# Performance work log

Measured on AMD Instinct MI355X. Metric: run time of the kernel, lower is better.

## Reference

```python
"""Hybrid autoregressive decoder trunk: 4 post-norm (DeepNorm) layers.

Each layer: macaron half-step SwiGLU FFN -> token mixing -> macaron half-step SwiGLU FFN,
with x <- LayerNorm(alpha * x + sublayer(x)) around every sub-layer.
Even layers: one combined input projection feeding two parallel head groups,
  (A) DSA-style sparse attention (lightweight indexer, top-k key selection, gathered keys) and
  (B) differential attention (two softmax maps per head, learned lambda);
  head outputs are concatenated into one output projection.
Odd layers: Conformer convolution module (pointwise+GLU, causal depthwise conv width 31,
  LayerNorm over channels, swish, pointwise).
A T5-style learned relative-position bias (32 log-spaced buckets per head, one table shared
by all layers) is added to the softmax logits of mixers A and B.

Input  x: (BATCH, SEQ, D_MODEL) float32
Output  : (BATCH, SEQ, D_MODEL)
"""
import math
import jax, jax.numpy as jnp
from jax import lax
import numpy as np

D_MODEL = 1024
BATCH = 2
SEQ = 8192
DEPTH = 4

HA = 8
DA = 64
HI = 8
DI = 64
TOPK_MAX = 256
HB = 4
DB = 64
CONV_W = 31
D_FF = 2816
NUM_BUCKETS = 32
MAX_DISTANCE = 128
QBLK = 128
ALPHA = (2 * DEPTH) ** 0.25
BETA = (8 * DEPTH) ** -0.25
LN_EPS = 1e-5
SPLITS = (HA * DA, HA * DA, HA * DA, HI * DI, DI, HI, HB * 2 * DB, HB * 2 * DB, HB * 2 * DB)
P_MIX = sum(SPLITS)


def layer_norm(x, g, b):
    xf = x.astype(jnp.float32)
    mu = jnp.mean(xf, axis=-1, keepdims=True)
    var = jnp.mean(jnp.square(xf - mu), axis=-1, keepdims=True)
    y = (xf - mu) * lax.rsqrt(var + LN_EPS)
    return (y * g.astype(jnp.float32) + b.astype(jnp.float32)).astype(x.dtype)


def rms_norm(x, g):
    xf = x.astype(jnp.float32)
    y = xf * lax.rsqrt(jnp.mean(jnp.square(xf), axis=-1, keepdims=True) + LN_EPS)
    return (y * g.astype(jnp.float32)).astype(x.dtype)


def swiglu_ffn(x, w_in, w_out):
    a, u = jnp.split(x @ w_in, 2, axis=-1)
    return (jax.nn.silu(a) * u) @ w_out


def t5_bucket(n):
    n = jnp.maximum(n, 0)
    max_exact = NUM_BUCKETS // 2
    nf = jnp.maximum(n, 1).astype(jnp.float32)
    large = max_exact + (jnp.log(nf / max_exact) / math.log(MAX_DISTANCE / max_exact)
                         * (NUM_BUCKETS - max_exact)).astype(jnp.int32)
    large = jnp.minimum(large, NUM_BUCKETS - 1)
    return jnp.where(n < max_exact, n, large)


def dsa_attention(q, k, v, iq, ik, iw, rel_bias):
    B, S = q.shape[0], q.shape[1]
    top_k = min(TOPK_MAX, S // 4)
    n_blocks = S // QBLK
    key_pos = jnp.arange(S)

    def block(i):
        t0 = i * QBLK
        qb = lax.dynamic_slice_in_dim(q, t0, QBLK, axis=1)
        iqb = lax.dynamic_slice_in_dim(iq, t0, QBLK, axis=1)
        iwb = lax.dynamic_slice_in_dim(iw, t0, QBLK, axis=1)
        qpos = t0 + jnp.arange(QBLK)
        causal = key_pos[None, :] <= qpos[:, None]
        idx_logits = jnp.einsum('bqhd,bsd->bqhs', iqb, ik) * (DI ** -0.5)
        score = jnp.einsum('bqh,bqhs->bqs', iwb, jax.nn.relu(idx_logits))
        score = jnp.where(causal[None], score.astype(jnp.float32), -jnp.inf)
        _, sel = lax.top_k(score, top_k)
        valid = sel <= qpos[None, :, None]
        k_sel = jax.vmap(lambda kk, ss: kk[ss])(k, sel)
        v_sel = jax.vmap(lambda vv, ss: vv[ss])(v, sel)
        logits = jnp.einsum('bqhd,bqkhd->bhqk', qb, k_sel).astype(jnp.float32) * (DA ** -0.5)
        bias = rel_bias[t5_bucket(qpos[None, :, None] - sel)]
        logits = logits + jnp.transpose(bias, (0, 3, 1, 2)).astype(jnp.float32)
        logits = jnp.where(valid[:, None], logits, -jnp.inf)
        p = jax.nn.softmax(logits, axis=-1).astype(v.dtype)
        return jnp.einsum('bhqk,bqkhd->bqhd', p, v_sel)

    out = lax.map(block, jnp.arange(n_blocks))
    return jnp.transpose(out, (1, 0, 2, 3, 4)).reshape(B, S, HA, DA)


def diff_attention(q, k, v, lam_full, rel_bias):
    B, S = q.shape[0], q.shape[1]
    n_blocks = S // QBLK
    key_pos = jnp.arange(S)

    def block(i):
        t0 = i * QBLK
        qb = lax.dynamic_slice_in_dim(q, t0, QBLK, axis=1)
        qpos = t0 + jnp.arange(QBLK)
        causal = key_pos[None, :] <= qpos[:, None]
        logits = jnp.einsum('bqhmd,bshmd->bhmqs', qb, k).astype(jnp.float32) * (DB ** -0.5)
        bias = rel_bias[t5_bucket(qpos[:, None] - key_pos[None, :])]
        logits = logits + jnp.transpose(bias, (2, 0, 1))[None, :, None].astype(jnp.float32)
        logits = jnp.where(causal[None, None, None], logits, -jnp.inf)
        p = jax.nn.softmax(logits, axis=-1)
        attn = (p[:, :, 0] - lam_full * p[:, :, 1]).astype(v.dtype)
        return jnp.einsum('bhqs,bshe->bqhe', attn, v)

    out = lax.map(block, jnp.arange(n_blocks))
    return jnp.transpose(out, (1, 0, 2, 3, 4)).reshape(B, S, HB, 2 * DB)


def attention_mixer(x, w_in, ik_g, ik_b, lam, subln_g, w_out, rel_bias, layer_idx):
    B, S, _ = x.shape
    h = x @ w_in
    qa, ka, va, iq, ik, iw, qb, kb, vb = jnp.split(h, np.cumsum(SPLITS)[:-1].tolist(), axis=-1)
    ik = layer_norm(ik, ik_g, ik_b)
    iw = iw * (HI ** -0.5)
    o_a = dsa_attention(qa.reshape(B, S, HA, DA), ka.reshape(B, S, HA, DA), va.reshape(B, S, HA, DA),
                        iq.reshape(B, S, HI, DI), ik, iw, rel_bias[:, :HA])
    lam_init = 0.8 - 0.6 * math.exp(-0.3 * layer_idx)
    lamf = lam.astype(jnp.float32)
    lam_full = jnp.exp(jnp.sum(lamf[0] * lamf[1])) - jnp.exp(jnp.sum(lamf[2] * lamf[3])) + lam_init
    o_b = diff_attention(qb.reshape(B, S, HB, 2, DB), kb.reshape(B, S, HB, 2, DB),
                         vb.reshape(B, S, HB, 2 * DB), lam_full, rel_bias[:, HA:])
    o_b = rms_norm(o_b, subln_g) * (1.0 - lam_init)
    o = jnp.concatenate([o_a.reshape(B, S, HA * DA), o_b.reshape(B, S, HB * 2 * DB)], axis=-1)
    return o @ w_out


def conv_module(x, w_in, dw, dw_b, g, b, w_out):
    h = x @ w_in
    a, gate = jnp.split(h, 2, axis=-1)
    h = a * jax.nn.sigmoid(gate)
    h = lax.conv_general_dilated(h, dw[:, None, :].astype(h.dtype), window_strides=(1,),
                                 padding=[(CONV_W - 1, 0)],
                                 dimension_numbers=('NWC', 'WIO', 'NWC'),
                                 feature_group_count=D_MODEL) + dw_b
    h = jax.nn.silu(layer_norm(h, g, b))
    return h @ w_out


def setup_inputs(seed: int = 0) -> dict:
    key = jax.random.key(seed)
    ks = jax.random.split(key, 24)
    n_even = (DEPTH + 1) // 2
    n_odd = DEPTH // 2
    D = D_MODEL
    f32 = jnp.float32
    nrm = lambda k, shape, s: (jax.random.normal(k, shape, f32) * s)
    return {
        "x": nrm(ks[0], (BATCH, SEQ, D), 1.0),
        "ffn_in": nrm(ks[1], (DEPTH, 2, D, 2 * D_FF), D ** -0.5),
        "ffn_out": nrm(ks[2], (DEPTH, 2, D_FF, D), BETA * D_FF ** -0.5),
        "ln_g": 1.0 + nrm(ks[3], (DEPTH, 3, D), 0.02),
        "ln_b": nrm(ks[4], (DEPTH, 3, D), 0.02),
        "rel_bias": nrm(ks[5], (NUM_BUCKETS, HA + HB), 0.5),
        "mix_w_in": nrm(ks[6], (n_even, D, P_MIX), D ** -0.5),
        "idx_k_g": 1.0 + nrm(ks[7], (n_even, DI), 0.02),
        "idx_k_b": nrm(ks[8], (n_even, DI), 0.02),
        "diff_lambda": nrm(ks[9], (n_even, 4, DB), 0.1),
        "diff_subln_g": 1.0 + nrm(ks[10], (n_even, 2 * DB), 0.02),
        "mix_w_out": nrm(ks[11], (n_even, D, D), BETA * D ** -0.5),
        "conv_w_in": nrm(ks[12], (n_odd, D, 2 * D), D ** -0.5),
        "conv_dw": nrm(ks[13], (n_odd, CONV_W, D), CONV_W ** -0.5),
        "conv_dw_b": nrm(ks[14], (n_odd, D), 0.02),
        "conv_ln_g": 1.0 + nrm(ks[15], (n_odd, D), 0.02),
        "conv_ln_b": nrm(ks[16], (n_odd, D), 0.02),
        "conv_w_out": nrm(ks[17], (n_odd, D, D), BETA * D ** -0.5),
    }


def reference(x, ffn_in, ffn_out, ln_g, ln_b, rel_bias, mix_w_in, idx_k_g, idx_k_b,
              diff_lambda, diff_subln_g, mix_w_out, conv_w_in, conv_dw, conv_dw_b,
              conv_ln_g, conv_ln_b, conv_w_out):
    for l in range(DEPTH):
        j = l // 2
        x = layer_norm(ALPHA * x + 0.5 * swiglu_ffn(x, ffn_in[l, 0], ffn_out[l, 0]), ln_g[l, 0], ln_b[l, 0])
        if l % 2 == 0:
            m = attention_mixer(x, mix_w_in[j], idx_k_g[j], idx_k_b[j], diff_lambda[j],
                                diff_subln_g[j], mix_w_out[j], rel_bias, l)
        else:
            m = conv_module(x, conv_w_in[j], conv_dw[j], conv_dw_b[j], conv_ln_g[j],
                            conv_ln_b[j], conv_w_out[j])
        x = layer_norm(ALPHA * x + m, ln_g[l, 1], ln_b[l, 1])
        x = layer_norm(ALPHA * x + 0.5 * swiglu_ffn(x, ffn_in[l, 1], ffn_out[l, 1]), ln_g[l, 2], ln_b[l, 2])
    return x
```

## Files before the change

### kernel.hip

```cpp
#include <hip/hip_runtime.h>
#include <hip/hip_cooperative_groups.h>
#include <cstdio>
#include <cstdint>
#include <cmath>
namespace cg = cooperative_groups;
namespace pg8 {
#define PG8_LAS __attribute__((address_space(3)))
typedef unsigned short bf16_t;
typedef short bf16x8 __attribute__((ext_vector_type(8)));
typedef float f32x4 __attribute__((ext_vector_type(4)));
typedef unsigned u32x4 __attribute__((ext_vector_type(4)));
constexpr int BM = 256, BK = 64, HALF = 128, HTB = HALF * BK * 2  , STAGE_BYTES = 8 * HTB, NXCD = 8, WGM = 8;

__host__ __device__ __forceinline__ int lds_byte(int r, int c) { const int st = (r >> 4) * 2 + (c >> 5), rr = r & 15, cc = c & 31, ob = rr * 64 + cc * 2; return st * 1024 + (ob ^ (((ob >> 9) & 1) << 5)); }
__host__ __device__ __forceinline__ void stage_rc(int b, int& R, int& C) { const int st = b / 1024, sb = b % 1024, swz = sb ^ (((sb >> 9) & 1) << 5); R = (st >> 1) * 16 + swz / 64; C = (st & 1) * 32 + (swz % 64) / 2; }
__host__ __device__ __forceinline__ int perm32(int rho) { const int n = rho >> 4, i = rho & 15; return 8 * (i >> 2) + 4 * n + (i & 3); }

struct Unit { int pm, pn; };
struct Gemm { const bf16_t* A; const bf16_t* Bt; int M, N, K; };

struct StaticOrder {
    int nM, nN, nwg, G, c;
    __host__ __device__ void init(int M, int N, int G_, int c_) { nM = M / BM; nN = N / BM; nwg = nM * nN; G = G_; c = c_; }
    __host__ __device__ bool next(int i, Unit& u) const {
// ... 39 lines not shown
                for (int n = 0; n < 2; ++n)
#pragma unroll
                    for (int e = 0; e < 4; ++e) { const float a = acc[ai][0][m][n][e], b = acc[ai][1][m][n][e];
                        const float s = sigmoidf_fast(mode ? b : a); r[4 * n + e] = mode ? a * s : a * s * b; }
                u32x4 w; w.x = cvt_pk_bf16(r[0], r[1]); w.y = cvt_pk_bf16(r[2], r[3]); w.z = cvt_pk_bf16(r[4], r[5]); w.w = cvt_pk_bf16(r[6], r[7]);
                *(u32x4*)rowp = w; }
    }
};
struct EpiRes {
    static constexpr bool PERM = false, AFTER_DRAIN = false;
    const float* base; float* out; int ldc; float alpha, scale;
    __device__ __forceinline__ void operator()(const f32x4 (&acc)[2][2][4][2], const Unit& u, int wr, int wc, int fr, int fq) const {
        const int col0 = u.pn * BM + wc * 32 + 4 * fq;
#pragma unroll
        for (int ai = 0; ai < 2; ++ai)
#pragma unroll
            for (int m = 0; m < 4; ++m) { const int r = u.pm * BM + ai * HALF + wr * 64 + m * 16 + fr; const size_t off = (size_t)r * ldc + col0;
#pragma unroll
                for (int bj = 0; bj < 2; ++bj)
#pragma unroll
                    for (int n = 0; n < 2; ++n) { const f32x4 bs = *(const f32x4*)(base + off + bj * HALF + n * 16);
                        *(f32x4*)(out + off + bj * HALF + n * 16) = bs * alpha + acc[ai][bj][m][n] * scale; } }
    }
};
template <class Epi, class Sched, bool ALIGN_EPI = false, bool SP2 = false>
__device__ __forceinline__ void gemm_phase(PG8_LAS unsigned char* lds, const Gemm g, const Sched& S, const Epi& E) {
    int tid_ = threadIdx.x; asm volatile("" : "+v"(tid_));
    const int tid = tid_, wid = __builtin_amdgcn_readfirstlane(tid >> 6), lane = tid & 63, wr = wid >> 2, wc = wid & 3, fr = lane & 15, fq = lane >> 4;
    const int K = g.K, nt = K / BK;
    unsigned voffA[2], voffB[2];
#pragma unroll
    for (int i = 0; i < 2; ++i) { int R, C; stage_rc(tid * 16 + i * 8192, R, C); const int Rb = Epi::PERM ? ((R & ~31) + perm32(R & 31)) : R;
        voffA[i] = (unsigned)(R * K + C) * 2u; voffB[i] = (unsigned)(Rb * K + C) * 2u; }
    const size_t kstep = (size_t)(BK * 2);
    const size_t hstep = (size_t)HALF * K * 2;
    const size_t tstep = 2 * hstep;
    const unsigned ldsw = (unsigned)wid * 1024u;
    const int aoff = lds_byte(wr * 64 + fr, fq * 8), boff = lds_byte(wc * 32 + fr, fq * 8);
#define PG8_SA(b, h) (((b) * 2 + (h)) * HTB)
#define PG8_SB(b, h) ((4 + (b) * 2 + (h)) * HTB)
#define PG8_STAGE(bufoff, gbase, voff) do { _Pragma("unroll") for (int _i = 0; _i < 2; ++_i) \
        __builtin_amdgcn_global_load_lds((const unsigned*)((const char*)(gbase) + (voff)[_i]), (PG8_LAS unsigned*)(lds + (bufoff) + ldsw + _i * 8192), 16, 0, 0); } while (0)
#define PG8_LDA(dst, b, h) do { _Pragma("unroll") for (int m = 0; m < 4; ++m) _Pragma("unroll") for (int k = 0; k < 2; ++k) dst[m][k] = *(const PG8_LAS bf16x8*)(lds + PG8_SA(b, h) + aoff + m * 2048 + k * 1024); } while (0)
#define PG8_LDB(dst, b, h) do { _Pragma("unroll") for (int n = 0; n < 2; ++n) _Pragma("unroll") for (int k = 0; k < 2; ++k) dst[n][k] = *(const PG8_LAS bf16x8*)(lds + PG8_SB(b, h) + boff + n * 2048 + k * 1024); } while (0)
#define PG8_MMA(ai, bj, At, Bt) do { __builtin_amdgcn_s_setprio(1); _Pragma("unroll") for (int m = 0; m < 4; ++m) _Pragma("unroll") for (int n = 0; n < 2; ++n) _Pragma("unroll") for (int k = 0; k < 2; ++k) \
        acc[ai][bj][m][n] = __builtin_amdgcn_mfma_f32_16x16x32_bf16(Bt[n][k], At[m][k], acc[ai][bj][m][n], 0, 0, 0); __builtin_amdgcn_s_setprio(0); } while (0)
#define PG8_WAIT_V(n) asm volatile("s_waitcnt vmcnt(" #n ")" ::: "memory")
#define PG8_WAIT_L(n) asm volatile("s_waitcnt lgkmcnt(" #n ")" ::: "memory")
#define PG8_BAR __builtin_amdgcn_s_barrier()
#define PG8_SCHED __builtin_amdgcn_sched_barrier(0)
    Unit cur, nxt; int ui = 0;
    if (!S.next(0, cur)) return;
    f32x4 acc[2][2][4][2];
#pragma unroll
    for (int a = 0; a < 2; ++a)
#pragma unroll
        for (int b = 0; b < 2; ++b)
#pragma unroll
            for (int m = 0; m < 4; ++m)
#pragma unroll
                for (int n = 0; n < 2; ++n) acc[a][b][m][n] = (f32x4){0.f, 0.f, 0.f, 0.f};
    bf16x8 At[4][2], B0[2][2], B1[2][2];
    const char* cA = (const char*)g.A + (size_t)cur.pm * tstep; const char* cB = (const char*)g.Bt + (size_t)cur.pn * tstep;
    S.a_ready(cur);
    if constexpr (SP2) {
        PG8_STAGE(PG8_SB(0, 0), cB, voffB); PG8_STAGE(PG8_SB(0, 1), cB + hstep, voffB); PG8_STAGE(PG8_SA(0, 0), cA, voffA); PG8_STAGE(PG8_SA(0, 1), cA + hstep, voffA);
        if (wr == 1) PG8_BAR;
        PG8_WAIT_V(2); PG8_BAR;
        PG8_STAGE(PG8_SB(1, 0), cB + kstep, voffB); PG8_STAGE(PG8_SA(1, 0), cA + kstep, voffA); PG8_STAGE(PG8_SB(1, 1), cB + hstep + kstep, voffB);
        PG8_WAIT_V(6); PG8_BAR;
    } else {
        PG8_STAGE(PG8_SB(0, 0), cB, voffB); PG8_STAGE(PG8_SA(0, 0), cA, voffA); PG8_STAGE(PG8_SB(0, 1), cB + hstep, voffB); PG8_STAGE(PG8_SA(0, 1), cA + hstep, voffA);
        if (wr == 1) PG8_BAR;
        PG8_WAIT_V(4); PG8_BAR;
        PG8_STAGE(PG8_SB(1, 0), cB + kstep, voffB); PG8_STAGE(PG8_SA(1, 0), cA + kstep, voffA); PG8_STAGE(PG8_SB(1, 1), cB + hstep + kstep, voffB);
        PG8_WAIT_V(6); PG8_BAR;
    }
    for (;;) {
        const bool has_next = S.next(ui + 1, nxt);
        const char* nA = has_next ? (const char*)g.A + (size_t)nxt.pm * tstep : cA; const char* nB = has_next ? (const char*)g.Bt + (size_t)nxt.pn * tstep : cB;
        for (int t = 0; t < nt; t += 2) {
            const bool last = (t == nt - 2);
            const char* a1 = cA + (size_t)(t + 1) * kstep;
            const char* a2 = last ? nA : cA + (size_t)(t + 2) * kstep; const char* b2 = last ? nB : cB + (size_t)(t + 2) * kstep;
            const char* a3 = a2 + kstep; const char* b3 = b2 + kstep;
            if (last && has_next) S.a_ready(nxt);
            if constexpr (SP2) {
            PG8_LDB(B0, 0, 0); PG8_LDB(B1, 0, 1); PG8_SCHED; PG8_LDA(At, 0, 0); PG8_STAGE(PG8_SA(1, 1), a1 + hstep, voffA);
            PG8_WAIT_V(8); PG8_WAIT_L(0); PG8_BAR; PG8_MMA(0, 0, At, B0); PG8_MMA(0, 1, At, B1); PG8_BAR; PG8_SCHED;
            PG8_LDA(At, 0, 1); PG8_STAGE(PG8_SB(0, 0), b2, voffB); PG8_STAGE(PG8_SB(0, 1), b2 + hstep, voffB); PG8_STAGE(PG8_SA(0, 0), a2, voffA);
            PG8_WAIT_V(8); PG8_WAIT_L(0); PG8_BAR; PG8_MMA(1, 0, At, B0); PG8_MMA(1, 1, At, B1); PG8_BAR; PG8_SCHED;
            PG8_LDB(B0, 1, 0); PG8_LDB(B1, 1, 1); PG8_SCHED; PG8_LDA(At, 1, 0); PG8_STAGE(PG8_SA(0, 1), a2 + hstep, voffA);
            PG8_WAIT_V(8); PG8_WAIT_L(0); PG8_BAR; PG8_MMA(0, 0, At, B0); PG8_MMA(0, 1, At, B1); PG8_BAR; PG8_SCHED;
            PG8_LDA(At, 1, 1); PG8_STAGE(PG8_SB(1, 0), b3, voffB); PG8_STAGE(PG8_SB(1, 1), b3 + hstep, voffB); PG8_STAGE(PG8_SA(1, 0), a3, voffA);
            PG8_WAIT_V(8); PG8_WAIT_L(0); PG8_BAR; PG8_MMA(1, 0, At, B0); PG8_MMA(1, 1, At, B1); PG8_BAR; PG8_SCHED;
            } else {
            PG8_LDB(B0, 0, 0); PG8_SCHED; PG8_LDA(At, 0, 0); PG8_STAGE(PG8_SA(1, 1), a1 + hstep, voffA);
            PG8_WAIT_L(8); PG8_BAR; PG8_WAIT_L(0); PG8_MMA(0, 0, At, B0); PG8_BAR; PG8_SCHED;
            PG8_LDB(B1, 0, 1); PG8_STAGE(PG8_SB(0, 0), b2, voffB);
            PG8_BAR; PG8_WAIT_L(0); PG8_MMA(0, 1, At, B1); PG8_BAR;
            PG8_LDA(At, 0, 1); PG8_STAGE(PG8_SA(0, 0), a2, voffA);
            PG8_BAR; PG8_WAIT_L(0); PG8_MMA(1, 0, At, B0); PG8_BAR; PG8_SCHED;
            PG8_STAGE(PG8_SB(0, 1), b2 + hstep, voffB);
            PG8_WAIT_V(6); PG8_BAR; PG8_MMA(1, 1, At, B1); PG8_BAR;
            PG8_LDB(B0, 1, 0); PG8_SCHED; PG8_LDA(At, 1, 0); PG8_STAGE(PG8_SA(0, 1), a2 + hstep, voffA);
            PG8_WAIT_L(8); PG8_BAR; PG8_WAIT_L(0); PG8_MMA(0, 0, At, B0); PG8_BAR; PG8_SCHED;
            PG8_LDB(B1, 1, 1); PG8_STAGE(PG8_SB(1, 0), b3, voffB);
            PG8_BAR; PG8_WAIT_L(0); PG8_MMA(0, 1, At, B1); PG8_BAR;
            PG8_LDA(At, 1, 1); PG8_STAGE(PG8_SA(1, 0), a3, voffA);
            PG8_BAR; PG8_WAIT_L(0); PG8_MMA(1, 0, At, B0); PG8_BAR; PG8_SCHED;
            PG8_STAGE(PG8_SB(1, 1), b3 + hstep, voffB);
            PG8_WAIT_V(6); PG8_BAR; PG8_MMA(1, 1, At, B1); PG8_BAR;
            }
        }
        if constexpr (ALIGN_EPI) { if (wr == 0) PG8_BAR; }
        if constexpr (!Epi::AFTER_DRAIN) { E(acc, cur, wr, wc, fr, fq); S.done(cur); }
        if (!has_next) break;
#pragma unroll
        for (int a = 0; a < 2; ++a)
#pragma unroll
            for (int b = 0; b < 2; ++b)
#pragma unroll
                for (int m = 0; m < 4; ++m)
#pragma unroll
                    for (int n = 0; n < 2; ++n) acc[a][b][m][n] = (f32x4){0.f, 0.f, 0.f, 0.f};
        cur = nxt; cA = nA; cB = nB; ++ui;
        if constexpr (ALIGN_EPI) { if (wr == 1) PG8_BAR; }
    }
    PG8_WAIT_V(0);
    if constexpr (!ALIGN_EPI) { if (wr == 0) PG8_BAR; }
    PG8_BAR;
    if constexpr (Epi::AFTER_DRAIN) { E.fused(acc, cur, wr, wc, fr, fq, lds, wid, lane); S.done(cur); }
#undef PG8_SA
#undef PG8_SB
#undef PG8_STAGE
#undef PG8_LDA
#undef PG8_LDB
#undef PG8_MMA
#undef PG8_WAIT_V
#undef PG8_WAIT_L
#undef PG8_BAR
#undef PG8_SCHED
}
}
#ifndef DUP_DIFF
#define DUP_DIFF 1
#endif
#ifndef DUP_DSA
#define DUP_DSA 1
#endif
#ifndef DUP_ATTB
#define DUP_ATTB 1
#endif
#ifndef EN_MASK
#define EN_MASK 0xffff
#endif
#define EN_PRO ((EN_MASK) & 1)
#define EN_GEMM1 ((EN_MASK) & 2)
#define EN_GEMM2 ((EN_MASK) & 4)
#define EN_GEMM3 ((EN_MASK) & 8)
#define EN_LN ((EN_MASK) & 16)
#define EN_IKLN ((EN_MASK) & 32)
#define EN_CONV ((EN_MASK) & 64)
#define EN_DIFF ((EN_MASK) & 128)
#define EN_DSA ((EN_MASK) & 256)
constexpr int SEQ = 8192, NB = 2, MTOK = NB * SEQ, DM = 1024, DFF = 2816, DEPTH = 4;
constexpr int PW = 3840;
constexpr int COL_QA = 0, COL_KA = 512, COL_VA = 1024, COL_IQ = 1536, COL_QB = 2048, COL_KB = 2560, COL_VB = 3072, COL_IK = 3584, COL_IW = 3648;
constexpr int PMIX = 3656;
constexpr float LN_EPS = 1e-5f;
constexpr float ALPHA = 1.6817928305074290f;
constexpr float LOG2E = 1.4426950408889634f;
constexpr int NTHREADS = 512, NWAVES = 8;
constexpr size_t MiB = 1u << 20;
constexpr size_t WS_WFI = 0, SZ_WFI = 11 * MiB;
constexpr size_t WS_WFO = 88 * MiB, SZ_WFO = 5632 * 1024;
constexpr size_t WS_WMI = 132 * MiB, SZ_WMI = (size_t)PW * 1024 * 2;
constexpr size_t WS_WMO = 147 * MiB, SZ_WMO = 2 * MiB;
constexpr size_t WS_WCI = 151 * MiB, SZ_WCI = 4 * MiB;
constexpr size_t WS_WCO = 159 * MiB, SZ_WCO = 2 * MiB;
constexpr size_t WS_XB = 164 * MiB;
constexpr size_t WS_PB = 196 * MiB;
constexpr size_t WS_Y = 316 * MiB;
constexpr size_t WS_SCR = 380 * MiB;
constexpr size_t WS_IK = 508 * MiB;
constexpr size_t WS_BITS = 510 * MiB;
constexpr size_t WS_END = 526 * MiB;
constexpr int LDS_BYTES = 131072 + 8192;
constexpr int LDS_LUT = 131072;

typedef unsigned short bf16;
typedef short bf16x8 __attribute__((ext_vector_type(8)));
typedef short s16x4 __attribute__((ext_vector_type(4)));
typedef float f32x4 __attribute__((ext_vector_type(4)));
typedef float f32x16 __attribute__((ext_vector_type(16)));
typedef unsigned u32x4 __attribute__((ext_vector_type(4)));
typedef unsigned u32x2 __attribute__((ext_vector_type(2)));
#define LAS __attribute__((address_space(3)))

__device__ __forceinline__ unsigned f2bf(float f) { unsigned u = __builtin_bit_cast(unsigned, f); return (u + 0x7fffu + ((u >> 16) & 1u)) >> 16; }
__device__ __forceinline__ unsigned pk2(float lo, float hi) { return f2bf(lo) | (f2bf(hi) << 16); }
__device__ __forceinline__ float bflo(unsigned w) { return __builtin_bit_cast(float, w << 16); }
__device__ __forceinline__ float bfhi(unsigned w) { return __builtin_bit_cast(float, w & 0xffff0000u); }
__device__ __forceinline__ float wave_sum(float v) {
#pragma unroll
    for (int o = 1; o < 64; o <<= 1) v += __shfl_xor(v, o);
    return v;
}
__device__ __forceinline__ int launder_tid() { int t = threadIdx.x; asm volatile("" : "+v"(t)); return t; }
__device__ __forceinline__ int wave_sum_i(int v) {
#pragma unroll
    for (int o = 1; o < 64; o <<= 1) v += __shfl_xor(v, o);
    return v;
}
__device__ __forceinline__ int crow(int r, int hi) { return (r & 3) + 8 * (r >> 2) + 4 * hi; }

struct Params { const float* in[18]; float* out; unsigned char* ws; int ph_lo, ph_hi; };

__device__ __forceinline__ int dest_row(int n, int mode, int NH) {
    if (mode == 0) return n;
    if (mode == 1) { const int hf = n >= NH ? 1 : 0, nn = n - hf * NH; return (nn >> 7) * 256 + hf * 128 + (nn & 127); }
    if (n < 2048) return n;
    if (n < 2112) return COL_IK + (n - 2048);
    if (n < 2120) return COL_IW + (n - 2112);
    return COL_QB + (n - 2120);
}
__device__ __forceinline__ void transpose_item(const float* W, int K, int N, bf16* WT, int mode, LAS float* scr, int item, int lane) {
    const int nblk = (N + 31) / 32, kb = item / nblk, nb = item % nblk, k0 = 64 * kb, n0 = 32 * nb;
    const int nr = n0 + (lane & 31);
#pragma unroll 8
    for (int i = 0; i < 32; ++i) { const int kk = 2 * i + (lane >> 5); scr[kk * 33 + (lane & 31)] = nr < N ? W[(size_t)(k0 + kk) * N + nr] : 0.f; }
    asm volatile("s_waitcnt lgkmcnt(0)" ::: "memory");
    const int c = lane & 7;
#pragma unroll
    for (int j = 0; j < 4; ++j) { const int n = (lane >> 3) + 8 * j; const LAS float* s = scr + (8 * c) * 33 + n;
        u32x4 o; o.x = pk2(s[0 * 33], s[1 * 33]); o.y = pk2(s[2 * 33], s[3 * 33]); o.z = pk2(s[4 * 33], s[5 * 33]); o.w = pk2(s[6 * 33], s[7 * 33]);
        if (n0 + n < N) *(u32x4*)(WT + (size_t)dest_row(n0 + n, mode, N / 2) * K + k0 + 8 * c) = o; }
    asm volatile("s_waitcnt lgkmcnt(0)" ::: "memory");
}
__device__ __forceinline__ void prologue_phase(const Params& p, unsigned char* lds) {
    const int tid = launder_tid(), lane = tid & 63, wave = __builtin_amdgcn_readfirstlane(tid >> 6);
    LAS float* scr = (LAS float*)((LAS unsigned char*)lds + wave * 16384);
    const int gw = blockIdx.x * NWAVES + wave, NGW = gridDim.x * NWAVES;
    unsigned char* ws = p.ws;
    constexpr int I_FI = (1024 / 64) * (5632 / 32), I_FO = (2816 / 64) * (1024 / 32), I_MI = (1024 / 64) * ((PMIX + 31) / 32), I_SQ = (1024 / 64) * (1024 / 32), I_CI = (1024 / 64) * (2048 / 32);
    constexpr int T_FI = 8 * I_FI, T_FO = 8 * I_FO, T_MI = 2 * I_MI, T_MO = 2 * I_SQ, T_CI = 2 * I_CI, T_CO = 2 * I_SQ;
    constexpr int NITEMS = T_FI + T_FO + T_MI + T_MO + T_CI + T_CO;
    for (int it = gw; it < NITEMS; it += NGW) {
        int r = it;
        if (r < T_FI) { const int w = r / I_FI; transpose_item(p.in[1] + (size_t)w * 1024 * 5632, 1024, 5632, (bf16*)(ws + WS_WFI + w * SZ_WFI), 1, scr, r % I_FI, lane); continue; } r -= T_FI;
        if (r < T_FO) { const int w = r / I_FO; transpose_item(p.in[2] + (size_t)w * 2816 * 1024, 2816, 1024, (bf16*)(ws + WS_WFO + w * SZ_WFO), 0, scr, r % I_FO, lane); continue; } r -= T_FO;
        if (r < T_MI) { const int w = r / I_MI; transpose_item(p.in[6] + (size_t)w * 1024 * PMIX, 1024, PMIX, (bf16*)(ws + WS_WMI + w * SZ_WMI), 2, scr, r % I_MI, lane); continue; } r -= T_MI;
        if (r < T_MO) { const int w = r / I_SQ; transpose_item(p.in[11] + (size_t)w * 1024 * 1024, 1024, 1024, (bf16*)(ws + WS_WMO + w * SZ_WMO), 0, scr, r % I_SQ, lane); continue; } r -= T_MO;
        if (r < T_CI) { const int w = r / I_CI; transpose_item(p.in[12] + (size_t)w * 1024 * 2048, 1024, 2048, (bf16*)(ws + WS_WCI + w * SZ_WCI), 1, scr, r % I_CI, lane); continue; } r -= T_CI;
        { const int w = r / I_SQ; transpose_item(p.in[17] + (size_t)w * 1024 * 1024, 1024, 1024, (bf16*)(ws + WS_WCO + w * SZ_WCO), 0, scr, r % I_SQ, lane); }
    }
    const float* x = p.in[0]; bf16* xb = (bf16*)(ws + WS_XB);
    for (int m = gw; m < MTOK; m += NGW) {
        const f32x4* xr = (const f32x4*)(x + (size_t)m * DM) + lane; u32x2* o = (u32x2*)(xb + (size_t)m * DM) + lane;
#pragma unroll
        for (int j = 0; j < 4; ++j) { const f32x4 v = xr[64 * j]; u32x2 w; w.x = pk2(v.x, v.y); w.y = pk2(v.z, v.w); o[64 * j] = w; }
    }
}
__device__ __forceinline__ void ln_phase(const float* Y, const float* g, const float* bta, float* X, bf16* XB) {
    const int tid = launder_tid(), lane = tid & 63, wave = __builtin_amdgcn_readfirstlane(tid >> 6);
    const int gw = blockIdx.x * NWAVES + wave, NGW = gridDim.x * NWAVES;
    f32x4 gv[4], bv[4];
#pragma unroll
    for (int j = 0; j < 4; ++j) { gv[j] = ((const f32x4*)g)[lane + 64 * j]; bv[j] = ((const f32x4*)bta)[lane + 64 * j]; }
    for (int m = gw; m < MTOK; m += NGW) {
        const f32x4* yr = (const f32x4*)(Y + (size_t)m * DM) + lane;
        f32x4 v[4]; float s = 0.f;
#pragma unroll
        for (int j = 0; j < 4; ++j) { v[j] = yr[64 * j]; s += (v[j].x + v[j].y) + (v[j].z + v[j].w); }
        const float mean = wave_sum(s) * (1.f / DM); float s2 = 0.f;
#pragma unroll
        for (int j = 0; j < 4; ++j) { v[j] = v[j] - mean; s2 += (v[j].x * v[j].x + v[j].y * v[j].y) + (v[j].z * v[j].z + v[j].w * v[j].w); }
        const float rstd = 1.0f / sqrtf(wave_sum(s2) * (1.f / DM) + LN_EPS);
        f32x4* xo = (f32x4*)(X + (size_t)m * DM) + lane; u32x2* bo = (u32x2*)(XB + (size_t)m * DM) + lane;
#pragma unroll
        for (int j = 0; j < 4; ++j) { const f32x4 o = v[j] * rstd * gv[j] + bv[j]; xo[64 * j] = o; u32x2 w; w.x = pk2(o.x, o.y); w.y = pk2(o.z, o.w); bo[64 * j] = w; }
    }
}
__device__ __forceinline__ void ikln_phase(const bf16* P, const float* g, const float* bta, bf16* IK) {
    const int gt = blockIdx.x * NTHREADS + launder_tid(), NT = gridDim.x * NTHREADS;
    for (int m = gt; m < MTOK; m += NT) {
        const u32x4* src = (const u32x4*)(P + (size_t)m * PW + COL_IK);
        float v[64]; float s = 0.f;
#pragma unroll
        for (int c = 0; c < 8; ++c) { const u32x4 w = src[c];
            v[8 * c + 0] = bflo(w.x); v[8 * c + 1] = bfhi(w.x); v[8 * c + 2] = bflo(w.y); v[8 * c + 3] = bfhi(w.y);
            v[8 * c + 4] = bflo(w.z); v[8 * c + 5] = bfhi(w.z); v[8 * c + 6] = bflo(w.w); v[8 * c + 7] = bfhi(w.w); }
#pragma unroll
        for (int i = 0; i < 64; ++i) s += v[i];
        const float mean = s * (1.f / 64.f); float s2 = 0.f;
#pragma unroll
        for (int i = 0; i < 64; ++i) { v[i] -= mean; s2 += v[i] * v[i]; }
        const float rstd = 1.0f / sqrtf(s2 * (1.f / 64.f) + LN_EPS);
        u32x4* dst = (u32x4*)(IK + (size_t)m * 64);
#pragma unroll
        for (int c = 0; c < 8; ++c) { u32x4 w;
            w.x = pk2(v[8 * c + 0] * rstd * g[8 * c + 0] + bta[8 * c + 0], v[8 * c + 1] * rstd * g[8 * c + 1] + bta[8 * c + 1]);
            w.y = pk2(v[8 * c + 2] * rstd * g[8 * c + 2] + bta[8 * c + 2], v[8 * c + 3] * rstd * g[8 * c + 3] + bta[8 * c + 3]);
            w.z = pk2(v[8 * c + 4] * rstd * g[8 * c + 4] + bta[8 * c + 4], v[8 * c + 5] * rstd * g[8 * c + 5] + bta[8 * c + 5]);
            w.w = pk2(v[8 * c + 6] * rstd * g[8 * c + 6] + bta[8 * c + 6], v[8 * c + 7] * rstd * g[8 * c + 7] + bta[8 * c + 7]);
            dst[c] = w; }
    }
}
__device__ __forceinline__ void conv_phase(const bf16* U, const float* dw, const float* dwb, const float* g, const float* bta, bf16* V) {
    const int tid = launder_tid(), lane = tid & 63, wave = __builtin_amdgcn_readfirstlane(tid >> 6);
    const int gw = blockIdx.x * NWAVES + wave, NGW = gridDim.x * NWAVES;
    for (int m = gw; m < MTOK; m += NGW) {
        const int t = m & (SEQ - 1);
        float acc[16];
#pragma unroll
        for (int jj = 0; jj < 2; ++jj) { const int c0 = lane * 8 + 512 * jj; const f32x4 b0 = *(const f32x4*)(dwb + c0), b1 = *(const f32x4*)(dwb + c0 + 4);
            acc[8 * jj + 0] = b0.x; acc[8 * jj + 1] = b0.y; acc[8 * jj + 2] = b0.z; acc[8 * jj + 3] = b0.w; acc[8 * jj + 4] = b1.x; acc[8 * jj + 5] = b1.y; acc[8 * jj + 6] = b1.z; acc[8 * jj + 7] = b1.w; }
        const int j0 = t >= 30 ? 0 : 30 - t;
        for (int j = j0; j < 31; ++j) {
            const bf16* urow = U + (size_t)(m - 30 + j) * DM; const float* wrow = dw + (size_t)j * DM;
#pragma unroll
            for (int jj = 0; jj < 2; ++jj) { const int c0 = lane * 8 + 512 * jj; const u32x4 u = *(const u32x4*)(urow + c0); const f32x4 w0 = *(const f32x4*)(wrow + c0), w1 = *(const f32x4*)(wrow + c0 + 4);
                acc[8 * jj + 0] += bflo(u.x) * w0.x; acc[8 * jj + 1] += bfhi(u.x) * w0.y; acc[8 * jj + 2] += bflo(u.y) * w0.z; acc[8 * jj + 3] += bfhi(u.y) * w0.w;
                acc[8 * jj + 4] += bflo(u.z) * w1.x; acc[8 * jj + 5] += bfhi(u.z) * w1.y; acc[8 * jj + 6] += bflo(u.w) * w1.z; acc[8 * jj + 7] += bfhi(u.w) * w1.w; }
        }
        float s = 0.f;
#pragma unroll
        for (int i = 0; i < 16; ++i) s += acc[i];
        const float mean = wave_sum(s) * (1.f / DM); float s2 = 0.f;
#pragma unroll
        for (int i = 0; i < 16; ++i) { acc[i] -= mean; s2 += acc[i] * acc[i]; }
        const float rstd = 1.0f / sqrtf(wave_sum(s2) * (1.f / DM) + LN_EPS);
#pragma unroll
        for (int jj = 0; jj < 2; ++jj) { const int c0 = lane * 8 + 512 * jj; float o[8];
#pragma unroll
            for (int e = 0; e < 8; ++e) { const float y = acc[8 * jj + e] * rstd * g[c0 + e] + bta[c0 + e]; o[e] = y * pg8::sigmoidf_fast(y); }
            u32x4 w; w.x = pk2(o[0], o[1]); w.y = pk2(o[2], o[3]); w.z = pk2(o[4], o[5]); w.w = pk2(o[6], o[7]);
            *(u32x4*)(V + (size_t)m * DM + c0) = w; }
    }
}
// ... 255 lines not shown
__device__ __forceinline__ void dsa_attn_unit(unsigned char* ldsg, const bf16* P, const unsigned long long* bits, bf16* O, int b, int h, int qb) {
    LAS unsigned char* lds = (LAS unsigned char*)ldsg;
    const int tid = launder_tid(), lane = tid & 63, wid = __builtin_amdgcn_readfirstlane(tid >> 6), r32 = lane & 31, hi = lane >> 5;
    const int q0 = qb * 256, qmin = q0 + wid * 32, myq = qmin + r32;
    const size_t rowbase = (size_t)b * SEQ;
    constexpr int RS = 144, TILE = 64 * RS;
    LAS float* wsf = (LAS float*)(lds + 4 * TILE) + wid * 32;
    const LAS float* lut = (const LAS float*)(lds + LDS_LUT) + h * 129;
    bf16x8 qr[4];
    { const bf16* qp = P + (rowbase + myq) * PW + COL_QA + h * 64 + hi * 8;
#pragma unroll
      for (int d0 = 0; d0 < 4; ++d0) qr[d0] = *(const bf16x8*)(qp + d0 * 16); }
    const int NT = 4 * qb + 4;
    f32x16 o[2];
#pragma unroll
    for (int d = 0; d < 2; ++d)
#pragma unroll
        for (int i = 0; i < 16; ++i) o[d][i] = 0.f;
    float mrun = -INFINITY, lrun = 0.f;
    const float SC = 0.125f * LOG2E;
    const int lrow = tid >> 3, lc16 = tid & 7;
    const bf16* kg = P + (rowbase + lrow) * PW + COL_KA + h * 64 + lc16 * 8;
    const bf16* vg = P + (rowbase + lrow) * PW + COL_VA + h * 64 + lc16 * 8;
    u32x4 kr = *(const u32x4*)kg, vr = *(const u32x4*)vg;
    const u32x2* brow = (const u32x2*)(bits + (rowbase + myq) * 128);
    u32x2 wnext = brow[0];
    const int q4 = (lane & 15) >> 2;
    const int vcol = (16 * ((lane >> 4) & 1) + 4 * (lane & 3)) * 2;
    for (int t = 0; t < NT; ++t) {
        const int buf = t & 1;
        LAS unsigned char* Kb = lds + buf * TILE; LAS unsigned char* Vb = lds + (2 + buf) * TILE;
        *(LAS u32x4*)(Kb + lrow * RS + lc16 * 16) = kr; *(LAS u32x4*)(Vb + lrow * RS + lc16 * 16) = vr;
        __syncthreads();
        const u32x2 w = wnext;
        if (t + 1 < NT) { kr = *(const u32x4*)(kg + (size_t)(64 * (t + 1)) * PW); vr = *(const u32x4*)(vg + (size_t)(64 * (t + 1)) * PW); wnext = brow[t + 1]; }
        const int kb0 = 64 * t;
        if (kb0 > qmin + 31) continue;
        if (!__any((w.x | w.y) != 0u)) continue;
        f32x16 p0, p1;
#pragma unroll
        for (int i = 0; i < 16; ++i) { p0[i] = 0.f; p1[i] = 0.f; }
#pragma unroll
        for (int d0 = 0; d0 < 4; ++d0) {
            const bf16x8 a0 = *(const LAS bf16x8*)(Kb + r32 * RS + (d0 * 16 + hi * 8) * 2);
            const bf16x8 a1 = *(const LAS bf16x8*)(Kb + (32 + r32) * RS + (d0 * 16 + hi * 8) * 2);
            p0 = __builtin_amdgcn_mfma_f32_32x32x16_bf16(a0, qr[d0], p0, 0, 0, 0);
            p1 = __builtin_amdgcn_mfma_f32_32x32x16_bf16(a1, qr[d0], p1, 0, 0, 0);
        }
        const unsigned wl = w.x >> (4 * hi), wh = w.y >> (4 * hi);
        if (qmin - (kb0 + 63) >= 128) {
            const float c = lut[128];
#pragma unroll
            for (int i = 0; i < 16; ++i) { const unsigned bm = 1u << ((i & 3) + 8 * (i >> 2));
                p0[i] = (wl & bm) ? p0[i] * SC + c : -INFINITY; p1[i] = (wh & bm) ? p1[i] * SC + c : -INFINITY; }
        } else {
#pragma unroll
            for (int i = 0; i < 16; ++i) { const unsigned bm = 1u << ((i & 3) + 8 * (i >> 2));
                const int n0 = myq - (kb0 + crow(i, hi)), n1 = n0 - 32;
                const float b0 = lut[n0 < 0 ? 0 : (n0 > 128 ? 128 : n0)], b1 = lut[n1 < 0 ? 0 : (n1 > 128 ? 128 : n1)];
                p0[i] = (wl & bm) ? p0[i] * SC + b0 : -INFINITY; p1[i] = (wh & bm) ? p1[i] * SC + b1 : -INFINITY; }
        }
        float rm = fmaxf(p0[0], p1[0]);
#pragma unroll
        for (int i = 1; i < 16; ++i) rm = fmaxf(rm, fmaxf(p0[i], p1[i]));
        rm = fmaxf(rm, __shfl_xor(rm, 32));
        const float mnew = fmaxf(mrun, rm);
        const float msafe = (mnew == -INFINITY) ? 0.f : mnew;
        const float f = (mrun == -INFINITY) ? 1.0f : __builtin_amdgcn_exp2f(mrun - msafe);
        mrun = mnew;
        float ls = 0.f;
#pragma unroll
        for (int i = 0; i < 16; ++i) { p0[i] = __builtin_amdgcn_exp2f(p0[i] - msafe); p1[i] = __builtin_amdgcn_exp2f(p1[i] - msafe); ls += p0[i] + p1[i]; }
        lrun = lrun * f + ls;
        if (__any(f != 1.0f)) {
            if (hi == 0) wsf[r32] = f;
            __builtin_amdgcn_wave_barrier();
#pragma unroll
            for (int i = 0; i < 16; ++i) { const float fi = wsf[crow(i, hi)]; o[0][i] *= fi; o[1][i] *= fi; }
            __builtin_amdgcn_wave_barrier();
        }
        bf16x8 pa[4]; pa[0] = pack8(p0, 0); pa[1] = pack8(p0, 1); pa[2] = pack8(p1, 0); pa[3] = pack8(p1, 1);
#pragma unroll
        for (int d0 = 0; d0 < 2; ++d0)
#pragma unroll
            for (int ks = 0; ks < 4; ++ks) {
                const LAS unsigned char* vp = Vb + (16 * ks + 4 * hi + q4) * RS + d0 * 64 + vcol;
                const s16x4 lo = vtr(vp), hh = vtr(vp + 8 * RS);
                const bf16x8 vf = __builtin_shufflevector(lo, hh, 0, 1, 2, 3, 4, 5, 6, 7);
                o[d0] = __builtin_amdgcn_mfma_f32_32x32x16_bf16(pa[ks], vf, o[d0], 0, 0, 0);
            }
    }
    lrun += __shfl_xor(lrun, 32);
    if (hi == 0) wsf[r32] = 1.0f / lrun;
    __builtin_amdgcn_wave_barrier();
#pragma unroll
    for (int i = 0; i < 16; ++i) { const float fi = wsf[crow(i, hi)];
        bf16* orow = O + (rowbase + qmin + crow(i, hi)) * DM + h * 64 + r32;
        orow[0] = (bf16)f2bf(o[0][i] * fi); orow[32] = (bf16)f2bf(o[1][i] * fi); }
    __syncthreads();
}

__device__ __forceinline__ void att_phase(const Params& p, unsigned char* ldsg, int layer) {
    const int tid = launder_tid();
    const int j = layer >> 1;
    unsigned char* ws = p.ws;
    const bf16* P = (const bf16*)(ws + WS_PB); const bf16* IK = (const bf16*)(ws + WS_IK); bf16* O = (bf16*)(ws + WS_XB);
    float* scr = (float*)(ws + WS_SCR) + (size_t)blockIdx.x * 16 * SEQ;
    LAS float* lut = (LAS float*)((LAS unsigned char*)ldsg + LDS_LUT);
    LAS float* misc = lut + 12 * 129;
    const float* relb = p.in[5];
    for (int i = tid; i < 12 * 129; i += NTHREADS) { const int hd = i / 129, n = i % 129; lut[i] = relb[t5_bucket(n) * 12 + hd] * LOG2E; }
    if (tid < 64) {
        const float* lam = p.in[9] + (size_t)j * 4 * 64;
        const float a = wave_sum(lam[tid] * lam[64 + tid]), bb = wave_sum(lam[128 + tid] * lam[192 + tid]);
        if (tid == 0) misc[0] = a, misc[1] = bb;
    }
    __syncthreads();
    const float lam_init = 0.8f - 0.6f * expf(-0.3f * (float)layer);
    const float lam_full = expf(misc[0]) - expf(misc[1]) + lam_init;
    const float* subg = p.in[10] + (size_t)j * 128;
    for (int rep = 0; rep < DUP_DIFF; ++rep)
    for (int c = blockIdx.x; c < 256; c += gridDim.x) {
        const int b = c >> 7, h = (c >> 5) & 3, i = c & 31;
        if (EN_DIFF) diff_unit(ldsg, P, O, b, h, 63 - i, lam_full, 1.0f - lam_init, subg);
        if (EN_DIFF) diff_unit(ldsg, P, O, b, h, i, lam_full, 1.0f - lam_init, subg);
    }
    unsigned long long* bits = (unsigned long long*)(ws + WS_BITS);
    for (int rep = 0; rep < DUP_DSA; ++rep)
    for (int c = blockIdx.x; c < 256; c += gridDim.x) {
#pragma unroll 1
        for (int kq = 0; kq < 4; ++kq) {
            const int id = (kq == 0) ? 1023 - c : (kq == 1) ? 512 + c : (kq == 2) ? 511 - c : c;
            if (EN_DSA) dsa_unit(ldsg, P, IK, bits, scr, id & 1, (id >> 1) * 16);
        }
    }
}
__device__ __forceinline__ void attb_phase(const Params& p, unsigned char* ldsg) {
    const int tid = launder_tid();
    unsigned char* ws = p.ws;
    const bf16* P = (const bf16*)(ws + WS_PB); bf16* O = (bf16*)(ws + WS_XB);
    const unsigned long long* bits = (const unsigned long long*)(ws + WS_BITS);
    LAS float* lut = (LAS float*)((LAS unsigned char*)ldsg + LDS_LUT);
    const float* relb = p.in[5];
    for (int i = tid; i < 8 * 129; i += NTHREADS) { const int hd = i / 129, n = i % 129; lut[i] = relb[t5_bucket(n) * 12 + hd] * LOG2E; }
    __syncthreads();
    for (int rep = 0; rep < DUP_ATTB; ++rep)
    for (int c = blockIdx.x; c < 256; c += gridDim.x) {
        const int b = c >> 7, h = (c >> 4) & 7, i = c & 15;
        dsa_attn_unit(ldsg, P, bits, O, b, h, 31 - i);
        dsa_attn_unit(ldsg, P, bits, O, b, h, i);
    }
}

__global__ void __launch_bounds__(NTHREADS, 2) fwd_kernel(Params p) {
    extern __shared__ __attribute__((aligned(16))) unsigned char lds[];
    cg::grid_group grid = cg::this_grid();
    unsigned char* ws = p.ws;
    bf16* XB = (bf16*)(ws + WS_XB); bf16* PB = (bf16*)(ws + WS_PB); float* Y = (float*)(ws + WS_Y);
    for (int ph = p.ph_lo; ph < p.ph_hi; ++ph) {
        if (ph > p.ph_lo) grid.sync();
        if (ph == 0) { if (EN_PRO) prologue_phase(p, lds); continue; }
        int l, s;
        if (ph < 13) { l = 0; s = ph - 1; } else if (ph < 23) { l = 1; s = ph - 13; } else if (ph < 35) { l = 2; s = ph - 23; } else { l = 3; s = ph - 35; }
        if (l & 1) s = (s < 4) ? s : (s == 4) ? 5 : s + 2;
        const int j = l >> 1;
        const float* base = (ph <= 2) ? p.in[0] : p.out;
        if (s == 0 || s == 9) {
            const int f = (s == 9);
            pg8::Gemm g{XB, (const bf16*)(ws + WS_WFI + (size_t)(l * 2 + f) * SZ_WFI), MTOK, 5632, 1024}; pg8::StaticOrder S; S.init(MTOK, 5632, gridDim.x, blockIdx.x);
            pg8::EpiAct E{PB, DFF, 0};
            if (EN_GEMM1) pg8::gemm_phase<pg8::EpiAct, pg8::StaticOrder, true, true>((PG8_LAS unsigned char*)lds, g, S, E);
        } else if (s == 3 && (l & 1)) {
            pg8::Gemm g{XB, (const bf16*)(ws + WS_WCI + (size_t)j * SZ_WCI), MTOK, 2048, 1024}; pg8::StaticOrder S; S.init(MTOK, 2048, gridDim.x, blockIdx.x);
            pg8::EpiAct E{PB, DM, 1};
            if (EN_GEMM1) pg8::gemm_phase<pg8::EpiAct, pg8::StaticOrder, true, true>((PG8_LAS unsigned char*)lds, g, S, E);
        } else if (s == 1 || s == 10) {
            const int f = (s == 10);
            pg8::Gemm g{PB, (const bf16*)(ws + WS_WFO + (size_t)(l * 2 + f) * SZ_WFO), MTOK, DM, DFF}; pg8::StaticOrder S; S.init(MTOK, DM, gridDim.x, blockIdx.x);
            pg8::EpiRes E{base, Y, DM, ALPHA, 0.5f};
            if (EN_GEMM2) pg8::gemm_phase<pg8::EpiRes, pg8::StaticOrder, true, true>((PG8_LAS unsigned char*)lds, g, S, E);
        } else if (s == 7) {
            const bf16* Wt = (l & 1) ? (const bf16*)(ws + WS_WCO + (size_t)j * SZ_WCO) : (const bf16*)(ws + WS_WMO + (size_t)j * SZ_WMO);
            pg8::Gemm g{XB, Wt, MTOK, DM, DM}; pg8::StaticOrder S; S.init(MTOK, DM, gridDim.x, blockIdx.x);
            pg8::EpiRes E{base, Y, DM, ALPHA, 1.0f};
            if (EN_GEMM2) pg8::gemm_phase<pg8::EpiRes, pg8::StaticOrder, true, true>((PG8_LAS unsigned char*)lds, g, S, E);
        } else if (s == 3) {
            pg8::Gemm g{XB, (const bf16*)(ws + WS_WMI + (size_t)j * SZ_WMI), MTOK, PW, 1024}; pg8::StaticOrder S; S.init(MTOK, PW, gridDim.x, blockIdx.x);
            pg8::EpiBf16 E{PB, PW};
            if (EN_GEMM3) pg8::gemm_phase<pg8::EpiBf16, pg8::StaticOrder, true, true>((PG8_LAS unsigned char*)lds, g, S, E);
        } else if (s == 2 || s == 8 || s == 11) {
            const int which = (s == 2) ? 0 : (s == 8) ? 1 : 2;
            if (EN_LN) ln_phase(Y, p.in[3] + (size_t)(l * 3 + which) * DM, p.in[4] + (size_t)(l * 3 + which) * DM, p.out, XB);
        } else if (s == 4) {
            if (EN_IKLN) ikln_phase(PB, p.in[7] + (size_t)j * 64, p.in[8] + (size_t)j * 64, (bf16*)(ws + WS_IK));
        } else if (s == 5 && !(l & 1)) {
            att_phase(p, lds, l);
        } else if (s == 6) {
            attb_phase(p, lds);
        } else if (s == 5) {
            if (EN_CONV) conv_phase(PB, p.in[13] + (size_t)j * 31 * DM, p.in[14] + (size_t)j * DM, p.in[15] + (size_t)j * DM, p.in[16] + (size_t)j * DM, XB);
        }
    }
}
constexpr int NPHASES = 45;

#ifndef ONE_LAUNCH
#define ONE_LAUNCH 1
#endif
extern "C" void kernel_launch(void* const* d_in, const int* in_sizes, int n_in, void* d_out, int out_size, void* d_ws, size_t ws_size, hipStream_t stream) {
    static int grid = 0;
    if (grid == 0) {
        if (n_in != 18 || in_sizes[0] != MTOK * DM || out_size != MTOK * DM || ws_size < WS_END) { fprintf(stderr, "kernel_launch: unexpected shapes (n_in %d, in0 %d, out %d, ws %zu)\n", n_in, n_in > 0 ? in_sizes[0] : -1, out_size, ws_size); grid = -1; return; }
        int dev = 0, cus = 0, per_cu = 0;
        if (hipGetDevice(&dev) != hipSuccess || hipDeviceGetAttribute(&cus, hipDeviceAttributeMultiprocessorCount, dev) != hipSuccess) { grid = -1; return; }
        if (hipFuncSetAttribute((const void*)fwd_kernel, hipFuncAttributeMaxDynamicSharedMemorySize, LDS_BYTES) != hipSuccess) { fprintf(stderr, "kernel_launch: hipFuncSetAttribute failed\n"); grid = -1; return; }
        if (hipOccupancyMaxActiveBlocksPerMultiprocessor(&per_cu, (const void*)fwd_kernel, NTHREADS, LDS_BYTES) != hipSuccess || per_cu < 1) { fprintf(stderr, "kernel_launch: occupancy query gave %d\n", per_cu); per_cu = 1; }
        (void)hipGetLastError();
        grid = cus;
    }
    if (grid < 0) return;
    Params p{};
    for (int i = 0; i < 18; ++i) p.in[i] = (const float*)d_in[i];
    p.out = (float*)d_out; p.ws = (unsigned char*)d_ws;
#if ONE_LAUNCH
    p.ph_lo = 0; p.ph_hi = NPHASES;
    void* args[] = {&p};
    hipError_t e = hipLaunchCooperativeKernel((const void*)fwd_kernel, dim3(grid), dim3(NTHREADS), args, LDS_BYTES, stream);
    if (e != hipSuccess) fprintf(stderr, "cooperative launch failed: %s (grid %d)\n", hipGetErrorString(e), grid);
#else
    for (int ph = 0; ph < NPHASES; ++ph) { p.ph_lo = ph; p.ph_hi = ph + 1; hipLaunchKernelGGL(fwd_kernel, dim3(grid), dim3(NTHREADS), LDS_BYTES, stream, p); }
#endif
}
```

Measured before the change: 6.971 ms.

## Replace grid.sync with hierarchical per-XCD atomic barrier between phases

Swaps the cooperative-groups grid barrier for a custom two-level barrier: blocks first count up within their XCD, then one leader per XCD meets at a top-level counter and releases its local group. The aim is to cut the cost of the roughly 44 grid-wide syncs in the persistent kernel. It adds a control area in the workspace that is zeroed with a memset each launch, spin loops with a timeout escape, and debug knobs that duplicate phases. The hand-written fences and the timeout break add correctness risk.

```diff
diff --git a/kernel.hip b/kernel.hip
--- a/kernel.hip
+++ b/kernel.hip
@@ -215,6 +215,18 @@
 #ifndef DUP_ATTB
 #define DUP_ATTB 1
 #endif
+#ifndef DUP_PH
+#define DUP_PH 0
+#endif
+#ifndef DUP_SYNC
+#define DUP_SYNC 0
+#endif
+#ifndef DUP_PRO
+#define DUP_PRO 1
+#endif
+#ifndef DUP_CONV
+#define DUP_CONV 1
+#endif
 #ifndef EN_MASK
 #define EN_MASK 0xffff
 #endif
@@ -248,7 +260,8 @@
 constexpr size_t WS_SCR = 380 * MiB;
 constexpr size_t WS_IK = 508 * MiB;
 constexpr size_t WS_BITS = 510 * MiB;
-constexpr size_t WS_END = 526 * MiB;
+constexpr size_t WS_CTL = 526 * MiB, CTL_BYTES = 65536;
+constexpr size_t WS_END = 527 * MiB;
 constexpr int LDS_BYTES = 131072 + 8192;
 constexpr int LDS_LUT = 131072;
 
@@ -810,19 +823,92 @@
     }
 }
 
+#define XB_TMO      128
+#define XB_XCNT(j)  (256  + 64 * (j))
+#define XB_XSUB(j)  (1280 + 64 * (j))
+#define XB_XGEN(j)  (2304 + 64 * (j))
+#define XB_TOP      3328
+#define XB_TOPGEN   3392
+#define XCD_BAR_WORDS 3456
+#define XB_SPIN_CAP (1u << 18)
+
+__device__ __forceinline__ unsigned xb_ld(unsigned* p)              { return __hip_atomic_load(p, __ATOMIC_RELAXED, __HIP_MEMORY_SCOPE_AGENT); }
+__device__ __forceinline__ unsigned xb_add(unsigned* p, unsigned v) { return __hip_atomic_fetch_add(p, v, __ATOMIC_RELAXED, __HIP_MEMORY_SCOPE_AGENT); }
+__device__ __forceinline__ unsigned xb_xcc_id() { return (unsigned)__builtin_amdgcn_s_getreg((3 << 11) | 20) & 0xFu; }
+#define XB_SPIN(cond, bar) do { unsigned _sp = 0; while (cond) { __builtin_amdgcn_s_sleep(1); \
+    if ((++_sp & 255u) == 0u) { if (xb_ld(&(bar)[XB_TMO])) break; if (_sp > XB_SPIN_CAP) { atomicAdd(&(bar)[XB_TMO], 1u); break; } } } } while (0)
+
+struct XcdBarrier {
+    unsigned* bar; unsigned x;
+    volatile LAS unsigned* st;
+};
+
+__device__ __forceinline__ XcdBarrier xcd_barrier_post(unsigned* bar, volatile LAS unsigned* st) {
+    XcdBarrier b; b.bar = bar; b.x = xb_xcc_id(); b.st = st;
+    if (threadIdx.x == 0) (void)xb_add(&bar[XB_XCNT(b.x)], 1u);
+    return b;
+}
+__device__ __forceinline__ void xcd_barrier_complete(unsigned* bar, unsigned x, unsigned& nloc, unsigned& nx) {
+    const unsigned G = gridDim.x * gridDim.y * gridDim.z;
+    unsigned sum, cnt, mine, sp = 0u;
+    for (;;) {
+        sum = 0u; cnt = 0u; mine = 0u;
+#pragma unroll
+        for (unsigned j = 0; j < 16; ++j) { const unsigned c = xb_ld(&bar[XB_XCNT(j)]); sum += c; cnt += (c > 0u) ? 1u : 0u; mine = (j == x) ? c : mine; }
+        if (sum == G) break;
+        __builtin_amdgcn_s_sleep(1);
+        if ((++sp & 255u) == 0u) { if (xb_ld(&bar[XB_TMO])) break; if (sp > XB_SPIN_CAP) { atomicAdd(&bar[XB_TMO], 1u); break; } }
+    }
+    nloc = mine > 0u ? mine : 1u; nx = cnt > 0u ? cnt : 1u;
+}
+
+__device__ __forceinline__ void xcd_barrier(const XcdBarrier& b) {
+    asm volatile("s_waitcnt vmcnt(0)" ::: "memory");
+    __syncthreads();
+    if (threadIdx.x == 0) {
+        unsigned* bar = b.bar;
+        __builtin_amdgcn_s_waitcnt(0);
+        unsigned nloc = b.st[0], nx = b.st[1];
+        if (nloc == 0u) { xcd_barrier_complete(bar, b.x, nloc, nx); b.st[0] = nloc; b.st[1] = nx; }
+        const unsigned old = xb_add(&bar[XB_XSUB(b.x)], 1u);
+        const unsigned gen = old / nloc;
+        if (old + 1u == (gen + 1u) * nloc) {
+            __builtin_amdgcn_fence(__ATOMIC_RELEASE, "agent");
+            asm volatile("s_waitcnt vmcnt(0)" ::: "memory");
+            const unsigned og = xb_add(&bar[XB_TOP], 1u);
+            const unsigned tg = og / nx;
+            if (og + 1u == (tg + 1u) * nx) xb_add(&bar[XB_TOPGEN], 1u);
+            else XB_SPIN(xb_ld(&bar[XB_TOPGEN]) == tg, bar);
+            __builtin_amdgcn_fence(__ATOMIC_ACQUIRE, "agent");
+            xb_add(&bar[XB_XGEN(b.x)], 1u);
+            asm volatile("s_waitcnt vmcnt(0)" ::: "memory");
+        } else {
+            XB_SPIN(xb_ld(&bar[XB_XGEN(b.x)]) == gen, bar);
+            __builtin_amdgcn_fence(__ATOMIC_ACQUIRE, "agent");
+            asm volatile("s_waitcnt vmcnt(0)" ::: "memory");
+        }
+    }
+    __syncthreads();
+}
+
 __global__ void __launch_bounds__(NTHREADS, 2) fwd_kernel(Params p) {
     extern __shared__ __attribute__((aligned(16))) unsigned char lds[];
     cg::grid_group grid = cg::this_grid();
+    volatile LAS unsigned* bst = (volatile LAS unsigned*)((LAS unsigned char*)lds + LDS_LUT + 7168);
+    if (threadIdx.x == 0) { bst[0] = 0u; bst[1] = 0u; }
+    __syncthreads();
+    XcdBarrier xbar = xcd_barrier_post((unsigned*)(p.ws + WS_CTL), bst);
     unsigned char* ws = p.ws;
     bf16* XB = (bf16*)(ws + WS_XB); bf16* PB = (bf16*)(ws + WS_PB); float* Y = (float*)(ws + WS_Y);
     for (int ph = p.ph_lo; ph < p.ph_hi; ++ph) {
-        if (ph > p.ph_lo) grid.sync();
-        if (ph == 0) { if (EN_PRO) prologue_phase(p, lds); continue; }
+        if (ph > p.ph_lo) { if (ph == 1) grid.sync(); else xcd_barrier(xbar); for (int e_ = 0; e_ < DUP_SYNC; ++e_) xcd_barrier(xbar); }
+        if (ph == 0) { for (int e_ = 0; e_ < DUP_PRO; ++e_) prologue_phase(p, lds); continue; }
         int l, s;
         if (ph < 13) { l = 0; s = ph - 1; } else if (ph < 23) { l = 1; s = ph - 13; } else if (ph < 35) { l = 2; s = ph - 23; } else { l = 3; s = ph - 35; }
         if (l & 1) s = (s < 4) ? s : (s == 4) ? 5 : s + 2;
         const int j = l >> 1;
         const float* base = (ph <= 2) ? p.in[0] : p.out;
+        for (int rep_ = 0; rep_ < (((DUP_PH >> s) & 1) ? 2 : 1); ++rep_)
         if (s == 0 || s == 9) {
             const int f = (s == 9);
             pg8::Gemm g{XB, (const bf16*)(ws + WS_WFI + (size_t)(l * 2 + f) * SZ_WFI), MTOK, 5632, 1024}; pg8::StaticOrder S; S.init(MTOK, 5632, gridDim.x, blockIdx.x);
@@ -856,7 +942,7 @@
         } else if (s == 6) {
             attb_phase(p, lds);
         } else if (s == 5) {
-            if (EN_CONV) conv_phase(PB, p.in[13] + (size_t)j * 31 * DM, p.in[14] + (size_t)j * DM, p.in[15] + (size_t)j * DM, p.in[16] + (size_t)j * DM, XB);
+            for (int e_ = 0; e_ < DUP_CONV; ++e_) conv_phase(PB, p.in[13] + (size_t)j * 31 * DM, p.in[14] + (size_t)j * DM, p.in[15] + (size_t)j * DM, p.in[16] + (size_t)j * DM, XB);
         }
     }
 }
@@ -880,6 +966,7 @@
     Params p{};
     for (int i = 0; i < 18; ++i) p.in[i] = (const float*)d_in[i];
     p.out = (float*)d_out; p.ws = (unsigned char*)d_ws;
+    if (hipMemsetAsync((char*)d_ws + WS_CTL, 0, CTL_BYTES, stream) != hipSuccess) { fprintf(stderr, "kernel_launch: memset failed\n"); return; }
 #if ONE_LAUNCH
     p.ph_lo = 0; p.ph_hi = NPHASES;
     void* args[] = {&p};
```

Result: faster. 6.193 ms (-11.2%).
